# Performance work log

Hardware: AMD Instinct MI355X
Metric: run time of the kernel (lower is better)

Reference implementation:

```python
import math
import jax, jax.numpy as jnp
from jax import lax
import numpy as np

D_MODEL = 1024
BATCH = 32
SEQ = 256
DEPTH = 1
DEC_BATCH = 2
DEC_SEQ = 2048

GRID_W = 64
M_INNER = 2 * D_MODEL
M_HEADDIM = 64
M_HEADS = M_INNER // M_HEADDIM
M_GROUPS = 4
M_HPG = M_HEADS // M_GROUPS
M_STATE = 128
M_CONV = 5
M_CHUNK = 128
M_XBC = M_INNER + 2 * M_GROUPS * M_STATE
R_WIDTH = D_MODEL
R_HEADSIZE = 64
R_HEADS = R_WIDTH // R_HEADSIZE
R_DECAY_RANK = 64
R_ICLR_RANK = 64
R_GATE_RANK = 128
R_COLS = 3 * R_WIDTH + 2 * R_DECAY_RANK + 2 * R_ICLR_RANK + R_GATE_RANK
IN_COLS = M_INNER + M_XBC + 2 * M_HEADS + R_COLS + 2 * D_MODEL
D_FF = -(-8 * D_MODEL // (3 * 256)) * 256


def rmsnorm(x, w, eps=1e-6):
    xf = x.astype(jnp.float32)
    y = xf * lax.rsqrt(jnp.mean(xf * xf, axis=-1, keepdims=True) + eps)
    return (y * w).astype(x.dtype)


def centred_dwconv(x, w, b):
    pad = M_CONV // 2
    l = x.shape[1]
    xp = jnp.pad(x, ((0, 0), (pad, pad), (0, 0)))
    return b + sum(xp[:, i:i + l] * w[i] for i in range(M_CONV))


def qshift_seq(x):
    q = x.shape[-1] // 4
    prev = jnp.pad(x[:, :-1], ((0, 0), (1, 0), (0, 0)))
    nxt = jnp.pad(x[:, 1:], ((0, 0), (0, 1), (0, 0)))
    return jnp.concatenate([prev[..., :q], nxt[..., q:2 * q], prev[..., 2 * q:3 * q], nxt[..., 3 * q:]], axis=-1)


def qshift_grid(x):
    b, l, ch = x.shape
    rows = l // GRID_W
    g = x.reshape(b, rows, GRID_W, ch)
    q = ch // 4
    left = jnp.pad(g[:, :, :-1, :q], ((0, 0), (0, 0), (1, 0), (0, 0)))
    right = jnp.pad(g[:, :, 1:, q:2 * q], ((0, 0), (0, 0), (0, 1), (0, 0)))
    up = jnp.pad(g[:, :-1, :, 2 * q:3 * q], ((0, 0), (1, 0), (0, 0), (0, 0)))
    down = jnp.pad(g[:, 1:, :, 3 * q:], ((0, 0), (0, 1), (0, 0), (0, 0)))
    return jnp.concatenate([left, right, up, down], axis=-1).reshape(b, l, ch)


def segsum_exp(a):
    t = a.shape[-1]
    cs = jnp.cumsum(a, axis=-1)
    mask = jnp.tril(jnp.ones((t, t), dtype=bool))
    return jnp.exp(jnp.where(mask, cs[..., :, None] - cs[..., None, :], -jnp.inf))


def ssd_scan(x, dt, a, bm, cm, h0):
    b, l, _, p = x.shape
    nc = l // M_CHUNK
    xs = (x * dt[..., None]).reshape(b, nc, M_CHUNK, M_GROUPS, M_HPG, p)
    da = jnp.moveaxis((dt * a).reshape(b, nc, M_CHUNK, M_GROUPS, M_HPG), 2, -1)
    bc = bm.reshape(b, nc, M_CHUNK, M_GROUPS, M_STATE)
    cc = cm.reshape(b, nc, M_CHUNK, M_GROUPS, M_STATE)
    da_cs = jnp.cumsum(da, axis=-1)
    lmat = segsum_exp(da)
    cb = jnp.einsum('bclgn,bcsgn->bcgls', cc, bc)
    y_diag = jnp.einsum('bcgls,bcgels,bcsgep->bclgep', cb, lmat, xs)
    decay_states = jnp.exp(da_cs[..., -1:] - da_cs)
    states = jnp.einsum('bclgn,bcgel,bclgep->bcgepn', bc, decay_states, xs)
    h0g = h0.astype(jnp.float32).reshape(b, M_GROUPS, M_HPG, p, M_STATE)
    states = jnp.concatenate([h0g[:, None], states], axis=1)
    chunk_a = jnp.moveaxis(jnp.pad(da_cs[..., -1], ((0, 0), (1, 0), (0, 0), (0, 0))), 1, -1)
    decay_chunk = segsum_exp(chunk_a)
    new_states = jnp.einsum('bgezc,bcgepn->bzgepn', decay_chunk, states)
    prev_states, final = new_states[:, :-1], new_states[:, -1]
    y_off = jnp.einsum('bclgn,bcgepn,bcgel->bclgep', cc, prev_states, jnp.exp(da_cs))
    y = (y_diag + y_off).reshape(b, l, M_HEADS, p)
    return y, final.reshape(b, M_HEADS, p, M_STATE)


def mamba_branch(z, xbc, dt_raw, h0_f, h0_b, p):
    f32 = jnp.float32
    b, l, _ = z.shape
    xbc = jax.nn.silu(centred_dwconv(xbc, p['conv_w'], p['conv_b'])).astype(f32)
    xm, bm, cm = jnp.split(xbc, [M_INNER, M_INNER + M_GROUPS * M_STATE], axis=-1)
    xm = xm.reshape(b, l, M_HEADS, M_HEADDIM)
    bm = bm.reshape(b, l, M_GROUPS, M_STATE)
    cm = cm.reshape(b, l, M_GROUPS, M_STATE)
    dt = jax.nn.softplus(dt_raw.reshape(b, l, 2, M_HEADS).astype(f32) + p['dt_bias'].astype(f32))
    a = -jnp.exp(p['a_log'].astype(f32))
    y_f, hf = ssd_scan(xm, dt[:, :, 0], a[0], bm, cm, h0_f)
    y_b, hb = ssd_scan(xm[:, ::-1], dt[:, ::-1, 1], a[1], bm[:, ::-1], cm[:, ::-1], h0_b)
    y = y_f + y_b[:, ::-1] + p['d_skip'].astype(f32)[:, None] * xm
    y = y.reshape(b, l, M_INNER) * jax.nn.silu(z.astype(f32))
    yg = y.reshape(b, l, M_GROUPS, M_INNER // M_GROUPS)
    yg = yg * lax.rsqrt(jnp.mean(yg * yg, axis=-1, keepdims=True) + 1e-5)
    y = yg.reshape(b, l, M_INNER) * p['m_norm_w']
    return y.astype(z.dtype), hf, hb


def to_heads(t):
    return t.reshape(*t.shape[:-1], R_HEADS, R_HEADSIZE)


def wkv7_scan(r, w, k, v, kk, a, s0):
    def step(s, inp):
        rt, wt, kt, vt, kkt, at = inp
        sa = jnp.einsum('dbhij,dbhj->dbhi', s, -kkt)
        s = s * wt[..., None, :] + sa[..., None] * (kkt * at)[..., None, :] + vt[..., None] * kt[..., None, :]
        return s, jnp.einsum('dbhij,dbhj->dbhi', s, rt)
    xs = tuple(jnp.moveaxis(t, 2, 0) for t in (r, w, k, v, kk, a))
    s, y = lax.scan(step, s0, xs)
    return jnp.moveaxis(y, 0, 2), s


def rwkv_branch(rw, shifted, s0_f, s0_b, p):
    f32 = jnp.float32
    b, l, _ = rw.shape
    xx = (rw + p['mu_shift'] * (shifted - rw)).astype(f32)
    widths = [R_WIDTH, R_DECAY_RANK, R_DECAY_RANK, R_WIDTH, R_WIDTH, R_ICLR_RANK, R_ICLR_RANK, R_GATE_RANK]
    r, wlf, wlb, k, v, alf, alb, glo = jnp.split(xx, np.cumsum(widths)[:-1].tolist(), axis=-1)
    w_logit = p['w0'][:, None, None, :] + jnp.einsum('dblr,drc->dblc', jnp.tanh(jnp.stack([wlf, wlb])), p['w2'])
    decay = jnp.exp(-jnp.exp(-jax.nn.softplus(-w_logit.astype(f32)) - 0.5))
    a = jax.nn.sigmoid(p['a0'][:, None, None, :] + jnp.einsum('dblr,drc->dblc', jnp.stack([alf, alb]), p['a2'])).astype(f32)
    g = jax.nn.sigmoid(glo) @ p['g2']
    kk = to_heads(k * p['k_k'])
    kk = kk * lax.rsqrt(jnp.sum(kk * kk, axis=-1, keepdims=True) + 1e-12)
    k_dir = k[None] * (1 + (a - 1) * p['k_a'])
    rh, vh = to_heads(r), to_heads(v)
    both = lambda t: jnp.stack([t, t[:, ::-1]])
    per_dir = lambda t: jnp.stack([t[0], t[1][:, ::-1]])
    y, s = wkv7_scan(both(rh), to_heads(per_dir(decay)), to_heads(per_dir(k_dir)), both(vh), both(kk),
                     to_heads(per_dir(a)), jnp.stack([s0_f, s0_b]).astype(f32))
    y = y[0] + y[1][:, ::-1]
    mean = jnp.mean(y, axis=-1, keepdims=True)
    var = jnp.mean(jnp.square(y - mean), axis=-1, keepdims=True)
    yn = ((y - mean) * lax.rsqrt(var + 64e-5)).reshape(b, l, R_WIDTH) * p['lnx_w'] + p['lnx_b']
    k_mean = to_heads(0.5 * (k_dir[0] + k_dir[1]))
    bonus = jnp.sum(rh * k_mean * p['r_k'], axis=-1, keepdims=True) * vh
    out = (yn + bonus.reshape(b, l, R_WIDTH)) * g
    return out.astype(rw.dtype), s[0], s[1]


def trunk_layer(x, mod, on_grid, ssm_f, ssm_b, wkv_f, wkv_b, p):
    sh1, sc1, gt1, sh2, sc2, gt2 = jnp.split(mod, 6, axis=-1)
    h = rmsnorm(x, p['norm1_w']) * (1 + sc1) + sh1
    proj = h @ p['w_in']
    o1 = M_INNER
    o2 = o1 + M_XBC
    o3 = o2 + 2 * M_HEADS
    o4 = o3 + R_COLS
    z, xbc, dt_raw, rw, gates = jnp.split(proj, [o1, o2, o3, o4], axis=-1)
    y_m, ssm_f, ssm_b = mamba_branch(z, xbc, dt_raw, ssm_f, ssm_b, p)
    shifted = qshift_grid(rw) if on_grid else qshift_seq(rw)
    y_r, wkv_f, wkv_b = rwkv_branch(rw, shifted, wkv_f, wkv_b, p)
    g_m, g_r = jnp.split(jax.nn.sigmoid(gates), 2, axis=-1)
    mix = (g_m * (y_m @ p['w_m_out']) + g_r * (y_r @ p['w_r_out'])) @ p['w_o']
    x = x + gt1 * mix
    h = rmsnorm(x, p['norm2_w']) * (1 + sc2) + sh2
    gg, uu = jnp.split(h @ p['w_gu'], 2, axis=-1)
    x = x + gt2 * ((jax.nn.silu(gg) * uu) @ p['w_down'])
    return x, ssm_f, ssm_b, wkv_f, wkv_b


def setup_inputs(seed: int = 0) -> dict:
    key = jax.random.key(seed)
    ks = iter(jax.random.split(key, 48))
    D = D_MODEL

    def nrm(shape, scale):
        return scale * jax.random.normal(next(ks), shape, jnp.float32)

    def unif(shape, lo, hi):
        return jax.random.uniform(next(ks), shape, jnp.float32, lo, hi)

    dt0 = jnp.exp(unif((DEPTH, 2, M_HEADS), math.log(1e-3), math.log(1e-1)))
    dt_bias = dt0 + jnp.log(-jnp.expm1(-dt0))
    a_log = jnp.log(unif((DEPTH, 2, M_HEADS), 1.0, 16.0))
    return {
        'x_prompt': nrm((BATCH, SEQ, D), 1.0),
        'x_sample': nrm((DEC_BATCH, DEC_SEQ, D), 1.0),
        'state_ssm_fwd': nrm((DEC_BATCH, DEPTH, M_HEADS, M_HEADDIM, M_STATE), 0.1),
        'state_ssm_bwd': nrm((DEC_BATCH, DEPTH, M_HEADS, M_HEADDIM, M_STATE), 0.1),
        'state_wkv_fwd': nrm((DEC_BATCH, DEPTH, R_HEADS, R_HEADSIZE, R_HEADSIZE), 0.5),
        'state_wkv_bwd': nrm((DEC_BATCH, DEPTH, R_HEADS, R_HEADSIZE, R_HEADSIZE), 0.5),
        'c': nrm((DEC_BATCH, D), 1.0),
        'c_ctx': nrm((D,), 1.0),
        'norm1_w': 1.0 + nrm((DEPTH, D), 0.02),
        'norm2_w': 1.0 + nrm((DEPTH, D), 0.02),
        'w_ada': nrm((DEPTH, D, 6 * D), D ** -0.5),
        'b_ada': nrm((DEPTH, 6 * D), 0.02),
        'w_in': nrm((DEPTH, D, IN_COLS), D ** -0.5),
        'conv_w': nrm((DEPTH, M_CONV, M_XBC), M_CONV ** -0.5),
        'conv_b': nrm((DEPTH, M_XBC), 0.02),
        'dt_bias': dt_bias,
        'a_log': a_log,
        'd_skip': 1.0 + nrm((DEPTH, M_HEADS), 0.1),
        'm_norm_w': 1.0 + nrm((DEPTH, M_INNER), 0.02),
        'mu_shift': unif((DEPTH, R_COLS), 0.0, 1.0),
        'w0': -0.5 + nrm((DEPTH, 2, R_WIDTH), 0.5),
        'w2': nrm((DEPTH, 2, R_DECAY_RANK, R_WIDTH), R_DECAY_RANK ** -0.5),
        'a0': nrm((DEPTH, 2, R_WIDTH), 0.1),
        'a2': nrm((DEPTH, 2, R_ICLR_RANK, R_WIDTH), R_ICLR_RANK ** -0.5),
        'g2': nrm((DEPTH, R_GATE_RANK, R_WIDTH), R_GATE_RANK ** -0.5),
        'k_k': 0.85 + nrm((DEPTH, R_WIDTH), 0.05),
        'k_a': 1.0 + nrm((DEPTH, R_WIDTH), 0.05),
        'r_k': nrm((DEPTH, R_HEADS, R_HEADSIZE), 0.1),
        'lnx_w': 1.0 + nrm((DEPTH, R_WIDTH), 0.02),
# ... rest of the reference not shown
```

## Files before the change

kernel.hip:

```cpp
#include <hip/hip_runtime.h>
#include <hip/hip_cooperative_groups.h>
#include <hip/hip_fp16.h>
#include <cstdio>
#include <cstdint>
namespace cg = cooperative_groups;

#ifndef MULTI_LAUNCH
#define MULTI_LAUNCH 0
#endif

#define DI __device__ __forceinline__
typedef __attribute__((ext_vector_type(8))) short bf16x8;
typedef __attribute__((ext_vector_type(4))) float f32x4;
typedef unsigned short u16;

#ifndef STEP_MASK
#define STEP_MASK 0xffffff
#endif
constexpr int SM = STEP_MASK;
constexpr int TG = 4096;
constexpr int NTOK = 12288;
constexpr int NPAD = 10752;
constexpr int NTHR = 512;
constexpr int SMEM_BYTES = 133120;

constexpr size_t OFF_WIN = 0;
constexpr size_t OFF_WGU = OFF_WIN + (size_t)NPAD * 1024 * 2;
constexpr size_t OFF_WDOWN = OFF_WGU + (size_t)5632 * 1024 * 2;
constexpr size_t OFF_WMOUT = OFF_WDOWN + (size_t)1024 * 2816 * 2;
constexpr size_t OFF_WROUT = OFF_WMOUT + (size_t)1024 * 2048 * 2;
constexpr size_t OFF_WO = OFF_WROUT + (size_t)1024 * 1024 * 2;
constexpr size_t OFF_W2T = OFF_WO + (size_t)1024 * 1024 * 2;
constexpr size_t OFF_A2T = OFF_W2T + 262144;
constexpr size_t OFF_G2T = OFF_A2T + 262144;
constexpr size_t OFF_MOD = OFF_G2T + 262144;
constexpr size_t OFF_GRP = OFF_MOD + 73728;
constexpr size_t OFF_Z = OFF_GRP;
constexpr size_t OFF_GATE = OFF_Z + (size_t)TG * 2048 * 2;
constexpr size_t OFF_XBC = OFF_GATE + (size_t)TG * 2048 * 2;
constexpr size_t OFF_WK = OFF_XBC + (size_t)TG * 3072 * 2;
constexpr size_t OFF_GR = OFF_WK + (size_t)TG * 16 * 1024;
constexpr size_t OFF_DT = OFF_GR + (size_t)TG * 1024 * 2;
constexpr size_t OFF_TL = OFF_DT + (size_t)TG * 64 * 4;
constexpr size_t OFF_SG = OFF_TL + (size_t)TG * 256 * 2;
constexpr size_t OFF_R = OFF_SG + (size_t)TG * 128 * 2;
constexpr size_t OFF_H1 = OFF_R;
constexpr size_t OFF_XBCRAW = OFF_H1 + (size_t)TG * 1024 * 2;
constexpr size_t OFF_RW = OFF_XBCRAW + (size_t)TG * 3072 * 2;
constexpr size_t OFF_SYF = OFF_R;
constexpr size_t OFF_SYB = OFF_SYF + (size_t)TG * 2048 * 2;
constexpr size_t OFF_WYF = OFF_SYB + (size_t)TG * 2048 * 2;
constexpr size_t OFF_WYB = OFF_WYF + (size_t)TG * 1024 * 2;
constexpr size_t OFF_YM = OFF_WYB + (size_t)TG * 1024 * 2;
constexpr size_t OFF_YR = OFF_YM + (size_t)TG * 2048 * 2;
constexpr size_t OFF_END = OFF_YR + (size_t)TG * 1024 * 2;
constexpr size_t OFF_U = OFF_XBC;
constexpr size_t OFF_H2 = OFF_GRP;
constexpr size_t OFF_ACT = OFF_H2 + (size_t)NTOK * 1024 * 2;

constexpr size_t OUT_SSMF = 12582912;
constexpr size_t OUT_SSMB = OUT_SSMF + 8388608;
constexpr size_t OUT_WKVF = OUT_SSMB + 8388608;
constexpr size_t OUT_WKVB = OUT_WKVF + 2097152;

struct Params {
  const float *x_prompt, *x_sample, *ssm_f, *ssm_b, *wkv_f, *wkv_b, *c, *c_ctx, *norm1_w, *norm2_w,
      *w_ada, *b_ada, *w_in, *conv_w, *conv_b, *dt_bias, *a_log, *d_skip, *m_norm_w, *mu_shift, *w0,
      *w2, *a0, *a2, *g2, *k_k, *k_a, *r_k, *lnx_w, *lnx_b, *w_m_out, *w_r_out, *w_o, *w_gu, *w_down,
      *final_norm_w;
  float* out;
  char* ws;
  int step_lo, step_hi;
};

DI int get_tid() {
  int t = threadIdx.x;
  asm volatile("" : "+v"(t));
  return t;
}
DI u16 f2bf(float f) {
  unsigned u = __float_as_uint(f);
  u += 0x7fffu + ((u >> 16) & 1u);
  return (u16)(u >> 16);
}
DI float bf2f(u16 h) { return __uint_as_float(((unsigned)h) << 16); }
DI float siluf(float x) { return x / (1.f + __expf(-x)); }
DI float sigm(float x) { return 1.f / (1.f + __expf(-x)); }
DI float wave_sum(float v) {
#pragma unroll
  for (int o = 32; o > 0; o >>= 1) v += __shfl_xor(v, o);
  return v;
}
DI unsigned pack2(float a, float b) { return (unsigned)f2bf(a) | ((unsigned)f2bf(b) << 16); }
DI int mrow_of(int tok) { return tok < 8192 ? 0 : 1 + ((tok - 8192) >> 11); }

DI void gemm_load(const int tid, const u16* A, int lda, const u16* B, int ldb, int k0, uint4 (&ra)[4], uint4 (&rb)[2]) {
#pragma unroll
  for (int i = 0; i < 4; ++i) {
    int idx = tid + i * 512;
    int row = idx >> 3, ch = idx & 7;
    ra[i] = *(const uint4*)(A + (size_t)row * lda + k0 + ch * 8);
  }
#pragma unroll
  for (int i = 0; i < 2; ++i) {
    int idx = tid + i * 512;
    int row = idx >> 3, ch = idx & 7;
    rb[i] = *(const uint4*)(B + (size_t)row * ldb + k0 + ch * 8);
  }
}
DI void gemm_store_lds(const int tid, char* sA, char* sB, const uint4 (&ra)[4], const uint4 (&rb)[2]) {
#pragma unroll
  for (int i = 0; i < 4; ++i) {
    int idx = tid + i * 512;
    int row = idx >> 3, ch = idx & 7;
    *(uint4*)(sA + row * 128 + ((ch ^ ((row >> 1) & 7)) << 4)) = ra[i];
  }
#pragma unroll
  for (int i = 0; i < 2; ++i) {
    int idx = tid + i * 512;
    int row = idx >> 3, ch = idx & 7;
    *(uint4*)(sB + row * 128 + ((ch ^ ((row >> 1) & 7)) << 4)) = rb[i];
  }
}
DI void gemm_compute(const char* sA, const char* sB, f32x4 (&acc)[4][4], int wm, int wn, int lane) {
#pragma unroll
  for (int kk = 0; kk < 2; ++kk) {
    bf16x8 a[4], b[4];
    const int ch = kk * 4 + (lane >> 4);
#pragma unroll
    for (int mf = 0; mf < 4; ++mf) {
      int row = wm * 64 + mf * 16 + (lane & 15);
      a[mf] = *(const bf16x8*)(sA + row * 128 + ((ch ^ ((row >> 1) & 7)) << 4));
    }
#pragma unroll
    for (int nf = 0; nf < 4; ++nf) {
      int row = wn * 64 + nf * 16 + (lane & 15);
      b[nf] = *(const bf16x8*)(sB + row * 128 + ((ch ^ ((row >> 1) & 7)) << 4));
    }
#pragma unroll
    for (int mf = 0; mf < 4; ++mf)
#pragma unroll
      for (int nf = 0; nf < 4; ++nf)
        acc[mf][nf] = __builtin_amdgcn_mfma_f32_16x16x32_bf16(a[mf], b[nf], acc[mf][nf], 0, 0, 0);
  }
}
DI void gemm_acc(const u16* A, int lda, const u16* B, int ldb, int K, f32x4 (&acc)[4][4], char* smem) {
  const int tid = get_tid(), lane = tid & 63, wave = tid >> 6;
  const int wm = wave >> 1, wn = wave & 1;
  char* sA0 = smem;
  char* sB0 = smem + 32768;
  char* sA1 = smem + 49152;
  char* sB1 = smem + 81920;
  uint4 ra[4], rb[2];
  const int nk = K >> 6;
  gemm_load(tid, A, lda, B, ldb, 0, ra, rb);
  gemm_store_lds(tid, sA0, sB0, ra, rb);
  __syncthreads();
  for (int kt = 0; kt < nk; ++kt) {
    const bool more = (kt + 1 < nk);
    if (more) gemm_load(tid, A, lda, B, ldb, (kt + 1) * 64, ra, rb);
    if (kt & 1) gemm_compute(sA1, sB1, acc, wm, wn, lane);
    else gemm_compute(sA0, sB0, acc, wm, wn, lane);
    if (more) {
      if (kt & 1) gemm_store_lds(tid, sA0, sB0, ra, rb);
      else gemm_store_lds(tid, sA1, sB1, ra, rb);
    }
    __syncthreads();
  }
}
DI void zero_acc(f32x4 (&acc)[4][4]) {
#pragma unroll
  for (int i = 0; i < 4; ++i)
#pragma unroll
    for (int j = 0; j < 4; ++j) acc[i][j] = f32x4{0.f, 0.f, 0.f, 0.f};
}

template <int MODE>
__device__ __forceinline__ void convT(const float* __restrict__ src, int K, int N, u16* __restrict__ dst, char* smem) {
  float* tile = (float*)smem;
  const int tid = get_tid();
  const int KT = K >> 6, NT = N >> 6;
  for (int t = blockIdx.x; t < KT * NT; t += gridDim.x) {
    int kt = t % KT, nt = t / KT;
#pragma unroll
    for (int i = 0; i < 8; ++i) {
      int idx = tid + i * 512;
      int r = idx >> 6, cc = idx & 63;
      tile[r * 65 + cc] = src[(size_t)(kt * 64 + r) * N + nt * 64 + cc];
    }
    __syncthreads();
    int n = tid >> 3, kc = tid & 7;
    unsigned w[4];
#pragma unroll
    for (int j = 0; j < 4; ++j)
      w[j] = pack2(tile[(kc * 8 + 2 * j) * 65 + n], tile[(kc * 8 + 2 * j + 1) * 65 + n]);
    int ng = nt * 64 + n;
    int row = ng;
    if (MODE == 1) {
      int isu = ng >= 2816;
      int nn = ng - isu * 2816;
      int j = nn >> 6, c2 = nn & 63;
      row = j * 128 + (c2 >> 5) * 64 + isu * 32 + (c2 & 31);
    }
    *(uint4*)(dst + (size_t)row * K + kt * 64 + kc * 8) = uint4{w[0], w[1], w[2], w[3]};
    __syncthreads();
  }
}

__device__ __forceinline__ void step_prep(const Params& p, char* smem) {
  const int tid = get_tid();
  char* ws = p.ws;
  {
    float* red = (float*)smem;
    float* mod = (float*)(ws + OFF_MOD);
    for (int item = blockIdx.x; item < 192; item += gridDim.x) {
      int c4 = tid & 7, kl = tid >> 3;
      float acc[12];
#pragma unroll
      for (int i = 0; i < 12; ++i) acc[i] = 0.f;
      for (int k = kl; k < 1024; k += 64) {
        float4 w = *(const float4*)(p.w_ada + (size_t)k * 6144 + item * 32 + c4 * 4);
        float s0 = siluf(p.c_ctx[k]), s1 = siluf(p.c[k]), s2 = siluf(p.c[1024 + k]);
        acc[0] += s0 * w.x; acc[1] += s0 * w.y; acc[2] += s0 * w.z; acc[3] += s0 * w.w;
        acc[4] += s1 * w.x; acc[5] += s1 * w.y; acc[6] += s1 * w.z; acc[7] += s1 * w.w;
        acc[8] += s2 * w.x; acc[9] += s2 * w.y; acc[10] += s2 * w.z; acc[11] += s2 * w.w;
      }
#pragma unroll
      for (int i = 0; i < 12; ++i) red[(kl * 8 + c4) * 12 + i] = acc[i];
      __syncthreads();
      if (tid < 96) {
        int cond = tid >> 5, col = tid & 31;
        int cc4 = col >> 2, e = col & 3;
        float s = 0.f;
        for (int k = 0; k < 64; ++k) s += red[(k * 8 + cc4) * 12 + cond * 4 + e];
        int n = item * 32 + col;
        mod[cond * 6144 + n] = s + p.b_ada[n];
      }
      __syncthreads();
    }
  }
  convT<0>(p.w_in, 1024, 10688, (u16*)(ws + OFF_WIN), smem);
  convT<1>(p.w_gu, 1024, 5632, (u16*)(ws + OFF_WGU), smem);
  convT<0>(p.w_down, 2816, 1024, (u16*)(ws + OFF_WDOWN), smem);
  convT<0>(p.w_m_out, 2048, 1024, (u16*)(ws + OFF_WMOUT), smem);
  convT<0>(p.w_r_out, 1024, 1024, (u16*)(ws + OFF_WROUT), smem);
  convT<0>(p.w_o, 1024, 1024, (u16*)(ws + OFF_WO), smem);
  convT<0>(p.w2, 64, 1024, (u16*)(ws + OFF_W2T), smem);
  convT<0>(p.w2 + 65536, 64, 1024, (u16*)(ws + OFF_W2T) + 65536, smem);
  convT<0>(p.a2, 64, 1024, (u16*)(ws + OFF_A2T), smem);
  convT<0>(p.a2 + 65536, 64, 1024, (u16*)(ws + OFF_A2T) + 65536, smem);
  convT<0>(p.g2, 128, 1024, (u16*)(ws + OFF_G2T), smem);
  {
    uint4* z = (uint4*)(ws + OFF_WIN + (size_t)10688 * 1024 * 2);
    for (int i = blockIdx.x * NTHR + tid; i < 8192; i += gridDim.x * NTHR) z[i] = uint4{0, 0, 0, 0};
  }
}

template <int WHICH>
__device__ __forceinline__ void step_norm(const Params& p, int g) {
  const int tid = get_tid(), lane = tid & 63, wave = tid >> 6;
  const float* mod = (const float*)(p.ws + OFF_MOD);
  const int nrows = WHICH == 0 ? TG : NTOK;
  u16* dst = (u16*)(p.ws + (WHICH == 0 ? OFF_H1 : OFF_H2));
  const float* nw = WHICH == 0 ? p.norm1_w : p.norm2_w;
  for (int r = blockIdx.x * 8 + wave; r < nrows; r += gridDim.x * 8) {
    int tok = WHICH == 0 ? g * TG + r : r;
    const float* xr;
    if (WHICH == 0) xr = tok < 8192 ? p.x_prompt + (size_t)tok * 1024 : p.x_sample + (size_t)(tok - 8192) * 1024;
    else xr = p.out + (size_t)tok * 1024;
    const float* mr = mod + mrow_of(tok) * 6144 + (WHICH == 0 ? 0 : 3072);
    float4 v[4];
    float ss = 0.f;
#pragma unroll
    for (int i = 0; i < 4; ++i) {
      v[i] = ((const float4*)xr)[i * 64 + lane];
      ss += v[i].x * v[i].x + v[i].y * v[i].y + v[i].z * v[i].z + v[i].w * v[i].w;
    }
    ss = wave_sum(ss);
    float rinv = rsqrtf(ss * (1.f / 1024.f) + 1e-6f);
#pragma unroll
    for (int i = 0; i < 4; ++i) {
      int col = (i * 64 + lane) * 4;
      float4 w4 = *(const float4*)(nw + col);
      float4 sh = *(const float4*)(mr + col);
      float4 sc = *(const float4*)(mr + 1024 + col);
      float h0 = v[i].x * rinv * w4.x * (1.f + sc.x) + sh.x;
      float h1 = v[i].y * rinv * w4.y * (1.f + sc.y) + sh.y;
      float h2 = v[i].z * rinv * w4.z * (1.f + sc.z) + sh.z;
      float h3 = v[i].w * rinv * w4.w * (1.f + sc.w) + sh.w;
      *(uint2*)(dst + (size_t)r * 1024 + col) = uint2{pack2(h0, h1), pack2(h2, h3)};
    }
  }
}

__device__ __forceinline__ void step_gemm1(const Params& p, char* smem) {
  char* ws = p.ws;
  const int tid = get_tid(), lane = tid & 63, wave = tid >> 6;
  const int wm = wave >> 1, wn = wave & 1;
  const u16* A = (const u16*)(ws + OFF_H1);
  const u16* Bt = (const u16*)(ws + OFF_WIN);
  u16* zb = (u16*)(ws + OFF_Z);
  u16* xr = (u16*)(ws + OFF_XBCRAW);
  float* dtb = (float*)(ws + OFF_DT);
  u16* rwb = (u16*)(ws + OFF_RW);
  u16* gb = (u16*)(ws + OFF_GATE);
  for (int t = blockIdx.x; t < 16 * 84; t += gridDim.x) {
    int mt = t & 15, nt = t >> 4;
    f32x4 acc[4][4];
    zero_acc(acc);
    gemm_acc(A + (size_t)mt * 256 * 1024, 1024, Bt + (size_t)nt * 128 * 1024, 1024, 1024, acc, smem);
    int nw0 = nt * 128 + wn * 64;
    if (nw0 >= 10688) continue;
#pragma unroll
    for (int mf = 0; mf < 4; ++mf)
#pragma unroll
      for (int nf = 0; nf < 4; ++nf)
#pragma unroll
        for (int j = 0; j < 4; ++j) {
          if (nf == 0 && j == 0) asm volatile("" ::: "memory");
          int m = mt * 256 + wm * 64 + mf * 16 + (lane >> 4) * 4 + j;
          int n = nw0 + nf * 16 + (lane & 15);
          float v = acc[mf][nf][j];
          if (nw0 < 2048) zb[(size_t)m * 2048 + n] = f2bf(v);
          else if (nw0 < 5120) xr[(size_t)m * 3072 + (n - 2048)] = f2bf(v);
          else if (nw0 < 5184) dtb[(size_t)m * 64 + (n - 5120)] = v;
          else if (nw0 < 8640) rwb[(size_t)m * 3456 + (n - 5184)] = f2bf(v);
          else gb[(size_t)m * 2048 + (n - 8640)] = f2bf(v);
        }
  }
}

__device__ __forceinline__ void step_cr1(const Params& p, int g) {
  char* ws = p.ws;
  const int tid = get_tid(), lane = tid & 63, wave = tid >> 6;
  const int Ls = g < 2 ? 256 : 2048;
  {
    const u16* xr = (const u16*)(ws + OFF_XBCRAW);
    u16* xo = (u16*)(ws + OFF_XBC);
    for (int idx = blockIdx.x * NTHR + tid; idx < TG * 384; idx += gridDim.x * NTHR) {
      int r = idx / 384, cc = idx - r * 384;
      int pos = r & (Ls - 1);
      float s[8];
      {
        float4 b0 = *(const float4*)(p.conv_b + cc * 8), b1 = *(const float4*)(p.conv_b + cc * 8 + 4);
        s[0] = b0.x; s[1] = b0.y; s[2] = b0.z; s[3] = b0.w; s[4] = b1.x; s[5] = b1.y; s[6] = b1.z; s[7] = b1.w;
      }
#pragma unroll
      for (int i = 0; i < 5; ++i) {
        int pp = pos + i - 2;
        if (pp >= 0 && pp < Ls) {
          uint4 u = *(const uint4*)(xr + (size_t)(r + i - 2) * 3072 + cc * 8);
          float4 w0 = *(const float4*)(p.conv_w + i * 3072 + cc * 8), w1 = *(const float4*)(p.conv_w + i * 3072 + cc * 8 + 4);
          s[0] += bf2f(u.x & 0xffff) * w0.x; s[1] += bf2f(u.x >> 16) * w0.y;
          s[2] += bf2f(u.y & 0xffff) * w0.z; s[3] += bf2f(u.y >> 16) * w0.w;
          s[4] += bf2f(u.z & 0xffff) * w1.x; s[5] += bf2f(u.z >> 16) * w1.y;
          s[6] += bf2f(u.w & 0xffff) * w1.z; s[7] += bf2f(u.w >> 16) * w1.w;
        }
      }
#pragma unroll
      for (int e = 0; e < 8; ++e) s[e] = siluf(s[e]);
      *(uint4*)(xo + (size_t)r * 3072 + cc * 8) = uint4{pack2(s[0], s[1]), pack2(s[2], s[3]), pack2(s[4], s[5]), pack2(s[6], s[7])};
    }
  }
  {
    const u16* rw = (const u16*)(ws + OFF_RW);
    __half* wk = (__half*)(ws + OFF_WK);
    u16* tl = (u16*)(ws + OFF_TL);
    u16* sg = (u16*)(ws + OFF_SG);
    const bool grid = (g == 2);
    for (int r = blockIdx.x * 8 + wave; r < TG; r += gridDim.x * 8) {
      int pos = r & (Ls - 1);
      for (int it = 0; it < 54; ++it) {
        int c = it * 64 + lane;
        float cur = bf2f(rw[(size_t)r * 3456 + c]);
        int q = c / 864;
        int dr;
        bool ok;
        if (!grid) {
          if (q & 1) { dr = 1; ok = pos < Ls - 1; } else { dr = -1; ok = pos > 0; }
        } else {
          if (q == 0) { dr = -1; ok = (pos & 63) != 0; }
          else if (q == 1) { dr = 1; ok = (pos & 63) != 63; }
          else if (q == 2) { dr = -64; ok = pos >= 64; }
          else { dr = 64; ok = pos < Ls - 64; }
        }
        float sh = ok ? bf2f(rw[(size_t)(r + dr) * 3456 + c]) : 0.f;
        float xx = cur + p.mu_shift[c] * (sh - cur);
        if (it < 16) {
          wk[((size_t)(r * 16 + it) * 8 + 0) * 64 + lane] = __float2half(xx);
        } else if (it == 16) {
          tl[(size_t)r * 256 + lane] = f2bf(tanhf(xx));
        } else if (it == 17) {
          tl[(size_t)r * 256 + 64 + lane] = f2bf(tanhf(xx));
        } else if (it < 34) {
          int h = it - 18;
          float kk = xx * p.k_k[h * 64 + lane];
          float ss = wave_sum(kk * kk);
// ... 374 lines not shown
    __half2 h1 = *reinterpret_cast<__half2*>(&u.y);
    float2 f0 = __half22float2(h0), f1 = __half22float2(h1);
    o[0] = f0.x; o[1] = f0.y; o[2] = f1.x; o[3] = f1.y;
  };
  auto stage_store = [&](int buf) {
    float r_[4], v_[4], k_[4], nkk_[4], w_[4], a_[4];
    unpack4(rg[0], r_); unpack4(rg[1], v_); unpack4(rg[2], k_); unpack4(rg[3], nkk_); unpack4(rg[4], w_); unpack4(rg[5], a_);
    float b_[4], kd_[4];
#pragma unroll
    for (int e = 0; e < 4; ++e) {
      b_[e] = -nkk_[e] * a_[e];
      kd_[e] = k_[e] * (1.f + (a_[e] - 1.f) * ka[e]);
    }
    float* dst = stage + ((size_t)((buf * 2 + lslot) * 16 + lstep) * 6) * 64 + sub * 4;
    *(float4*)(dst + 0 * 64) = float4{nkk_[0], nkk_[1], nkk_[2], nkk_[3]};
    *(float4*)(dst + 1 * 64) = float4{w_[0], w_[1], w_[2], w_[3]};
    *(float4*)(dst + 2 * 64) = float4{b_[0], b_[1], b_[2], b_[3]};
    *(float4*)(dst + 3 * 64) = float4{kd_[0], kd_[1], kd_[2], kd_[3]};
    *(float4*)(dst + 4 * 64) = float4{r_[0], r_[1], r_[2], r_[3]};
    *(float4*)(dst + 5 * 64) = float4{v_[0], v_[1], v_[2], v_[3]};
  };
  prefetch(0);
  stage_store(0);
  __syncthreads();
  for (int tb = 0; tb < ntb; ++tb) {
    const bool more = tb + 1 < ntb;
    if (more) prefetch(tb + 1);
    if (act) {
      const float* sb = stage + ((size_t)(((tb & 1) * 2 + slot) * 16) * 6) * 64;
      for (int st = 0; st < 16; ++st) {
        const float* v6 = sb + st * 384 + jg * 16;
        float nkk[16], w[16], bb[16], kd[16], rr[16];
#pragma unroll
        for (int q = 0; q < 4; ++q) {
          float4 t0 = *(const float4*)(v6 + 0 * 64 + q * 4);
          nkk[q * 4] = t0.x; nkk[q * 4 + 1] = t0.y; nkk[q * 4 + 2] = t0.z; nkk[q * 4 + 3] = t0.w;
          float4 t1 = *(const float4*)(v6 + 1 * 64 + q * 4);
          w[q * 4] = t1.x; w[q * 4 + 1] = t1.y; w[q * 4 + 2] = t1.z; w[q * 4 + 3] = t1.w;
          float4 t2 = *(const float4*)(v6 + 2 * 64 + q * 4);
          bb[q * 4] = t2.x; bb[q * 4 + 1] = t2.y; bb[q * 4 + 2] = t2.z; bb[q * 4 + 3] = t2.w;
          float4 t3 = *(const float4*)(v6 + 3 * 64 + q * 4);
          kd[q * 4] = t3.x; kd[q * 4 + 1] = t3.y; kd[q * 4 + 2] = t3.z; kd[q * 4 + 3] = t3.w;
          float4 t4 = *(const float4*)(v6 + 4 * 64 + q * 4);
          rr[q * 4] = t4.x; rr[q * 4 + 1] = t4.y; rr[q * 4 + 2] = t4.z; rr[q * 4 + 3] = t4.w;
        }
        float vi = sb[st * 384 + 5 * 64 + row];
        float sa = 0.f;
#pragma unroll
        for (int c = 0; c < 16; ++c) sa += S[c] * nkk[c];
        sa += dpp_xor1(sa);
        sa += dpp_xor2(sa);
        float y = 0.f;
#pragma unroll
        for (int c = 0; c < 16; ++c) {
          S[c] = S[c] * w[c] + (sa * bb[c] + vi * kd[c]);
          y += S[c] * rr[c];
        }
        y += dpp_xor1(y);
        y += dpp_xor2(y);
        if (jg == 0) ylds[(slot * 16 + st) * 64 + row] = y;
      }
    }
    __syncthreads();
    if (more) stage_store((tb + 1) & 1);
    if (lact) {
      int s = tb * 16 + lstep;
      int pos = ld ? Ls - 1 - s : s;
      int r = lb * Ls + pos;
      float4 yv = *(const float4*)(ylds + (lslot * 16 + lstep) * 64 + sub * 4);
      *(uint2*)(yout + (size_t)r * 1024 + lh * 64 + sub * 4) = uint2{pack2(yv.x, yv.y), pack2(yv.z, yv.w)};
    }
    __syncthreads();
  }
  if (g < 2 && act) {
    float* so = p.out + (d ? OUT_WKVB : OUT_WKVF) + ((size_t)((g * 16 + b) * 16 + h) * 64 + row) * 64 + jg * 16;
#pragma unroll
    for (int c = 0; c < 16; ++c) so[c] = S[c];
  }
}

__device__ __forceinline__ void step_scan(const Params& p, char* smem, int g) {
  const int G = gridDim.x;
  if (g < 2) {
    if (SM & 8192) for (int ch = blockIdx.x; ch < 1024; ch += G) ssd_chain(p, smem, g, ch);
    if (SM & 16384) for (int it = blockIdx.x; it < 256; it += G) wkv_pair(p, smem, g, it * 2, 2);
  } else {
    if (SM & 8192) for (int ch = blockIdx.x; ch < 128; ch += G) ssd_chain(p, smem, g, ch);
    if (SM & 16384) for (int it = (G - 1 - blockIdx.x); it < 64; it += G) wkv_pair(p, smem, g, it, 1);
  }
}

__device__ __forceinline__ void step_fin(const Params& p, int g) {
  char* ws = p.ws;
  const int tid = get_tid(), lane = tid & 63, wave = tid >> 6;
  const int gw = blockIdx.x * 8 + wave, nw = gridDim.x * 8;
  {
    const u16* yf = (const u16*)(ws + OFF_SYF);
    const u16* yb = (const u16*)(ws + OFF_SYB);
    const u16* xbc = (const u16*)(ws + OFF_XBC);
    const u16* zb = (const u16*)(ws + OFF_Z);
    u16* ym = (u16*)(ws + OFF_YM);
    for (int it = gw; it < TG * 4; it += nw) {
      int r = it >> 2, gq = it & 3;
      int ch = gq * 512 + lane * 8;
      uint4 a = *(const uint4*)(yf + (size_t)r * 2048 + ch);
      uint4 b = *(const uint4*)(yb + (size_t)r * 2048 + ch);
      uint4 x = *(const uint4*)(xbc + (size_t)r * 3072 + ch);
      uint4 z = *(const uint4*)(zb + (size_t)r * 2048 + ch);
      float dsk = p.d_skip[ch >> 6];
      unsigned aw[4] = {a.x, a.y, a.z, a.w}, bw[4] = {b.x, b.y, b.z, b.w}, xw[4] = {x.x, x.y, x.z, x.w}, zw[4] = {z.x, z.y, z.z, z.w};
      float y[8];
      float ss = 0.f;
#pragma unroll
      for (int e = 0; e < 8; ++e) {
        int sh = (e & 1) * 16;
        float yy = bf2f((u16)(aw[e >> 1] >> sh)) + bf2f((u16)(bw[e >> 1] >> sh)) + dsk * bf2f((u16)(xw[e >> 1] >> sh));
        yy *= siluf(bf2f((u16)(zw[e >> 1] >> sh)));
        y[e] = yy;
        ss += yy * yy;
      }
      ss = wave_sum(ss);
      float rinv = rsqrtf(ss * (1.f / 512.f) + 1e-5f);
      float4 w0 = *(const float4*)(p.m_norm_w + ch), w1 = *(const float4*)(p.m_norm_w + ch + 4);
      *(uint4*)(ym + (size_t)r * 2048 + ch) =
          uint4{pack2(y[0] * rinv * w0.x, y[1] * rinv * w0.y), pack2(y[2] * rinv * w0.z, y[3] * rinv * w0.w),
                pack2(y[4] * rinv * w1.x, y[5] * rinv * w1.y), pack2(y[6] * rinv * w1.z, y[7] * rinv * w1.w)};
    }
  }
  {
    const u16* yf = (const u16*)(ws + OFF_WYF);
    const u16* yb = (const u16*)(ws + OFF_WYB);
    const __half* wk = (const __half*)(ws + OFF_WK);
    const u16* gr = (const u16*)(ws + OFF_GR);
    u16* yr = (u16*)(ws + OFF_YR);
    for (int it = gw; it < TG * 16; it += nw) {
      int r = it >> 4, h = it & 15;
      int c = h * 64 + lane;
      float y = bf2f(yf[(size_t)r * 1024 + c]) + bf2f(yb[(size_t)r * 1024 + c]);
      float mean = wave_sum(y) * (1.f / 64.f);
      float dy = y - mean;
      float var = wave_sum(dy * dy) * (1.f / 64.f);
      float yn = dy * rsqrtf(var + 64e-5f) * p.lnx_w[c] + p.lnx_b[c];
      const __half* rec = wk + ((size_t)(r * 16 + h) * 8) * 64 + lane;
      float rr = __half2float(rec[0]), vv = __half2float(rec[64]), kk = __half2float(rec[128]);
      float af = __half2float(rec[5 * 64]), ab = __half2float(rec[7 * 64]);
      float kmean = kk * (1.f + (0.5f * (af + ab) - 1.f) * p.k_a[c]);
      float bs = wave_sum(rr * kmean * p.r_k[c]);
      float o = (yn + bs * vv) * bf2f(gr[(size_t)r * 1024 + c]);
      yr[(size_t)r * 1024 + c] = f2bf(o);
    }
  }
}

__device__ __forceinline__ void step_outproj(const Params& p, char* smem) {
  char* ws = p.ws;
  const int tid = get_tid(), lane = tid & 63, wave = tid >> 6;
  const int wm = wave >> 1, wn = wave & 1;
  const u16* ym = (const u16*)(ws + OFF_YM);
  const u16* yr = (const u16*)(ws + OFF_YR);
  const u16* gb = (const u16*)(ws + OFF_GATE);
  u16* U = (u16*)(ws + OFF_U);
  for (int t = blockIdx.x; t < 128; t += gridDim.x) {
    int mt = t & 15, nt = t >> 4;
    f32x4 acc[4][4];
    zero_acc(acc);
    gemm_acc(ym + (size_t)mt * 256 * 2048, 2048, (const u16*)(ws + OFF_WMOUT) + (size_t)nt * 128 * 2048, 2048, 2048, acc, smem);
#pragma unroll
    for (int mf = 0; mf < 4; ++mf)
#pragma unroll
      for (int nf = 0; nf < 4; ++nf)
#pragma unroll
        for (int j = 0; j < 4; ++j) {
          if (nf == 0 && j == 0) asm volatile("" ::: "memory");
          int m = mt * 256 + wm * 64 + mf * 16 + (lane >> 4) * 4 + j;
          int n = nt * 128 + wn * 64 + nf * 16 + (lane & 15);
          U[(size_t)m * 1024 + n] = f2bf(sigm(bf2f(gb[(size_t)m * 2048 + n])) * acc[mf][nf][j]);
        }
  }
  for (int t = blockIdx.x; t < 128; t += gridDim.x) {
    int mt = t & 15, nt = t >> 4;
    f32x4 acc[4][4];
    zero_acc(acc);
    gemm_acc(yr + (size_t)mt * 256 * 1024, 1024, (const u16*)(ws + OFF_WROUT) + (size_t)nt * 128 * 1024, 1024, 1024, acc, smem);
#pragma unroll
    for (int mf = 0; mf < 4; ++mf)
#pragma unroll
      for (int nf = 0; nf < 4; ++nf)
#pragma unroll
        for (int j = 0; j < 4; ++j) {
          if (nf == 0 && j == 0) asm volatile("" ::: "memory");
          int m = mt * 256 + wm * 64 + mf * 16 + (lane >> 4) * 4 + j;
          int n = nt * 128 + wn * 64 + nf * 16 + (lane & 15);
          float v = bf2f(U[(size_t)m * 1024 + n]) + sigm(bf2f(gb[(size_t)m * 2048 + 1024 + n])) * acc[mf][nf][j];
          U[(size_t)m * 1024 + n] = f2bf(v);
        }
  }
}

__device__ __forceinline__ void step_wo(const Params& p, char* smem, int g) {
  char* ws = p.ws;
  const int tid = get_tid(), lane = tid & 63, wave = tid >> 6;
  const int wm = wave >> 1, wn = wave & 1;
  const u16* U = (const u16*)(ws + OFF_U);
  const float* mod = (const float*)(ws + OFF_MOD);
  for (int t = blockIdx.x; t < 128; t += gridDim.x) {
    int mt = t & 15, nt = t >> 4;
    f32x4 acc[4][4];
    zero_acc(acc);
    gemm_acc(U + (size_t)mt * 256 * 1024, 1024, (const u16*)(ws + OFF_WO) + (size_t)nt * 128 * 1024, 1024, 1024, acc, smem);
#pragma unroll
    for (int mf = 0; mf < 4; ++mf)
#pragma unroll
      for (int nf = 0; nf < 4; ++nf)
#pragma unroll
        for (int j = 0; j < 4; ++j) {
          if (nf == 0 && j == 0) asm volatile("" ::: "memory");
          int m = mt * 256 + wm * 64 + mf * 16 + (lane >> 4) * 4 + j;
          int n = nt * 128 + wn * 64 + nf * 16 + (lane & 15);
          int tok = g * TG + m;
          const float* xr = tok < 8192 ? p.x_prompt + (size_t)tok * 1024 : p.x_sample + (size_t)(tok - 8192) * 1024;
          float gt1 = mod[mrow_of(tok) * 6144 + 2048 + n];
          p.out[(size_t)tok * 1024 + n] = xr[n] + gt1 * acc[mf][nf][j];
        }
  }
}

__device__ __forceinline__ void step_gu(const Params& p, char* smem) {
  char* ws = p.ws;
  const int tid = get_tid(), lane = tid & 63, wave = tid >> 6;
  const int wm = wave >> 1, wn = wave & 1;
  const u16* H2 = (const u16*)(ws + OFF_H2);
  u16* act = (u16*)(ws + OFF_ACT);
  for (int t = blockIdx.x; t < 48 * 44; t += gridDim.x) {
    int mt = t % 48, nt = t / 48;
    f32x4 acc[4][4];
    zero_acc(acc);
    gemm_acc(H2 + (size_t)mt * 256 * 1024, 1024, (const u16*)(ws + OFF_WGU) + (size_t)nt * 128 * 1024, 1024, 1024, acc, smem);
#pragma unroll
    for (int mf = 0; mf < 4; ++mf)
#pragma unroll
      for (int nf = 0; nf < 2; ++nf)
#pragma unroll
        for (int j = 0; j < 4; ++j) {
          if (nf == 0 && j == 0) asm volatile("" ::: "memory");
          int m = mt * 256 + wm * 64 + mf * 16 + (lane >> 4) * 4 + j;
          int n = nt * 64 + wn * 32 + nf * 16 + (lane & 15);
          float gg = acc[mf][nf][j], uu = acc[mf][nf + 2][j];
          act[(size_t)m * 2816 + n] = f2bf(siluf(gg) * uu);
        }
  }
}

__device__ __forceinline__ void step_down(const Params& p, char* smem) {
  char* ws = p.ws;
  const int tid = get_tid(), lane = tid & 63, wave = tid >> 6;
  const int wm = wave >> 1, wn = wave & 1;
  const u16* act = (const u16*)(ws + OFF_ACT);
  const float* mod = (const float*)(ws + OFF_MOD);
  for (int t = blockIdx.x; t < 48 * 8; t += gridDim.x) {
    int mt = t % 48, nt = t / 48;
    f32x4 acc[4][4];
    zero_acc(acc);
    gemm_acc(act + (size_t)mt * 256 * 2816, 2816, (const u16*)(ws + OFF_WDOWN) + (size_t)nt * 128 * 2816, 2816, 2816, acc, smem);
#pragma unroll
    for (int mf = 0; mf < 4; ++mf)
#pragma unroll
      for (int nf = 0; nf < 4; ++nf)
#pragma unroll
        for (int j = 0; j < 4; ++j) {
          if (nf == 0 && j == 0) asm volatile("" ::: "memory");
          int m = mt * 256 + wm * 64 + mf * 16 + (lane >> 4) * 4 + j;
          int n = nt * 128 + wn * 64 + nf * 16 + (lane & 15);
          float gt2 = mod[mrow_of(m) * 6144 + 5120 + n];
          p.out[(size_t)m * 1024 + n] += gt2 * acc[mf][nf][j];
        }
  }
}

__device__ __forceinline__ void step_final(const Params& p) {
  const int tid = get_tid(), lane = tid & 63, wave = tid >> 6;
  for (int r = blockIdx.x * 8 + wave; r < NTOK; r += gridDim.x * 8) {
    float* xr = p.out + (size_t)r * 1024;
    float4 v[4];
    float ss = 0.f;
#pragma unroll
    for (int i = 0; i < 4; ++i) {
      v[i] = ((const float4*)xr)[i * 64 + lane];
      ss += v[i].x * v[i].x + v[i].y * v[i].y + v[i].z * v[i].z + v[i].w * v[i].w;
    }
    ss = wave_sum(ss);
    float rinv = rsqrtf(ss * (1.f / 1024.f) + 1e-6f);
#pragma unroll
    for (int i = 0; i < 4; ++i) {
      float4 w4 = ((const float4*)p.final_norm_w)[i * 64 + lane];
      ((float4*)xr)[i * 64 + lane] = float4{v[i].x * rinv * w4.x, v[i].y * rinv * w4.y, v[i].z * rinv * w4.z, v[i].w * rinv * w4.w};
    }
  }
}

constexpr int NSTEPS = 29;

__global__ void __launch_bounds__(NTHR) mega(Params p) {
  __shared__ __attribute__((aligned(16))) char smem[SMEM_BYTES];
  for (int step = p.step_lo; step <= p.step_hi; ++step) {
    if (step == 0) { if (SM & 1) step_prep(p, smem); }
    else if (step <= 24) {
      int g = (step - 1) >> 3, s = (step - 1) & 7;
      switch (s) {
        case 0: if (SM & 2) step_norm<0>(p, g); break;
        case 1: if (SM & 4) step_gemm1(p, smem); break;
        case 2: if (SM & 8) step_cr1(p, g); break;
        case 3: if (SM & 16) step_r2(p, smem); break;
        case 4: if (SM & 32) step_scan(p, smem, g); break;
        case 5: if (SM & 64) step_fin(p, g); break;
        case 6: if (SM & 128) step_outproj(p, smem); break;
        default: if (SM & 256) step_wo(p, smem, g); break;
      }
    } else if (step == 25) { if (SM & 512) step_norm<1>(p, 0); }
    else if (step == 26) { if (SM & 1024) step_gu(p, smem); }
    else if (step == 27) { if (SM & 2048) step_down(p, smem); }
    else { if (SM & 4096) step_final(p); }
    if (step < p.step_hi) {
#if !MULTI_LAUNCH
      cg::this_grid().sync();
#endif
    }
  }
}

extern "C" void kernel_launch(void* const* d_in, const int* in_sizes, int n_in, void* d_out, int out_size,
                              void* d_ws, size_t ws_size, hipStream_t stream) {
  Params p{};
  const float** pp = (const float**)&p;
  for (int i = 0; i < 36; ++i) pp[i] = (const float*)d_in[i];
  p.out = (float*)d_out;
  p.ws = (char*)d_ws;
  if (ws_size < OFF_END) fprintf(stderr, "workspace too small: %zu < %zu\n", ws_size, (size_t)OFF_END);
#if MULTI_LAUNCH
  for (int s = 0; s < NSTEPS; ++s) {
    p.step_lo = s;
    p.step_hi = s;
    hipLaunchKernelGGL(mega, dim3(256), dim3(NTHR), 0, stream, p);
  }
#else
  static int grid_blocks = 0;
  if (!grid_blocks) {
    int dev = 0, cus = 0, per_cu = 0;
    hipGetDevice(&dev);
    hipDeviceGetAttribute(&cus, hipDeviceAttributeMultiprocessorCount, dev);
    hipOccupancyMaxActiveBlocksPerMultiprocessor(&per_cu, mega, NTHR, 0);
    if (per_cu < 1) per_cu = 1;
    if (per_cu > 1) per_cu = 1;
    grid_blocks = cus * per_cu;
  }
  p.step_lo = 0;
  p.step_hi = NSTEPS - 1;
  void* args[] = {&p};
  hipError_t e = hipLaunchCooperativeKernel((void*)mega, dim3(grid_blocks), dim3(NTHR), args, 0, stream);
  if (e != hipSuccess) fprintf(stderr, "cooperative launch failed: %s (grid %d)\n", hipGetErrorString(e), grid_blocks);
#endif
}
```

Before: 5.423 ms.

## Replace cooperative grid sync with hierarchical XCD-aware atomic barrier

```diff
diff --git a/kernel.hip b/kernel.hip
--- a/kernel.hip
+++ b/kernel.hip
@@ -18,11 +18,19 @@
 #define STEP_MASK 0xffffff
 #endif
 constexpr int SM = STEP_MASK;
+#ifndef REPEAT_MASK
+#define REPEAT_MASK 0
+#endif
+#ifndef XSYNC
+#define XSYNC 0
+#endif
+constexpr int RM = REPEAT_MASK;
 constexpr int TG = 4096;
 constexpr int NTOK = 12288;
 constexpr int NPAD = 10752;
 constexpr int NTHR = 512;
 constexpr int SMEM_BYTES = 133120;
+constexpr int XCD_BAR_WORDS_C = 3456;
 
 constexpr size_t OFF_WIN = 0;
 constexpr size_t OFF_WGU = OFF_WIN + (size_t)NPAD * 1024 * 2;
@@ -54,6 +62,8 @@
 constexpr size_t OFF_YM = OFF_WYB + (size_t)TG * 1024 * 2;
 constexpr size_t OFF_YR = OFF_YM + (size_t)TG * 2048 * 2;
 constexpr size_t OFF_END = OFF_YR + (size_t)TG * 1024 * 2;
+constexpr size_t OFF_BAR = OFF_END;
+constexpr size_t WS_NEED = OFF_BAR + XCD_BAR_WORDS_C * 4;
 constexpr size_t OFF_U = OFF_XBC;
 constexpr size_t OFF_H2 = OFF_GRP;
 constexpr size_t OFF_ACT = OFF_H2 + (size_t)NTOK * 1024 * 2;
@@ -93,6 +103,69 @@
 }
 DI unsigned pack2(float a, float b) { return (unsigned)f2bf(a) | ((unsigned)f2bf(b) << 16); }
 DI int mrow_of(int tok) { return tok < 8192 ? 0 : 1 + ((tok - 8192) >> 11); }
+
+
+#define XB_TMO      128
+#define XB_XCNT(j)  (256  + 64 * (j))
+#define XB_XSUB(j)  (1280 + 64 * (j))
+#define XB_XGEN(j)  (2304 + 64 * (j))
+#define XB_TOP      3328
+#define XB_TOPGEN   3392
+#define XCD_BAR_WORDS 3456
+#define XB_SPIN_CAP (1u << 22)
+#define LAS __attribute__((address_space(3)))
+DI unsigned xb_ld(unsigned* p) { return __hip_atomic_load(p, __ATOMIC_RELAXED, __HIP_MEMORY_SCOPE_AGENT); }
+DI unsigned xb_add(unsigned* p, unsigned v) { return __hip_atomic_fetch_add(p, v, __ATOMIC_RELAXED, __HIP_MEMORY_SCOPE_AGENT); }
+DI unsigned xb_xcc_id() { return (unsigned)__builtin_amdgcn_s_getreg((3 << 11) | 20) & 0xFu; }
+#define XB_SPIN(cond, bar) do { unsigned _sp = 0; while (cond) { __builtin_amdgcn_s_sleep(1); \
+    if ((++_sp & 255u) == 0u) { if (xb_ld(&(bar)[XB_TMO])) break; if (_sp > XB_SPIN_CAP) { atomicAdd(&(bar)[XB_TMO], 1u); break; } } } } while (0)
+struct XcdBarrier { unsigned* bar; unsigned x; volatile LAS unsigned* st; };
+DI XcdBarrier xcd_barrier_post(unsigned* bar, volatile LAS unsigned* st) {
+  XcdBarrier b; b.bar = bar; b.x = xb_xcc_id(); b.st = st;
+  if (threadIdx.x == 0) (void)xb_add(&bar[XB_XCNT(b.x)], 1u);
+  return b;
+}
+DI void xcd_barrier_complete(unsigned* bar, unsigned x, unsigned& nloc, unsigned& nx) {
+  const unsigned G = gridDim.x * gridDim.y * gridDim.z;
+  unsigned sum, cnt, mine, sp = 0u;
+  for (;;) {
+    sum = 0u; cnt = 0u; mine = 0u;
+#pragma unroll
+    for (unsigned j = 0; j < 16; ++j) { const unsigned c = xb_ld(&bar[XB_XCNT(j)]); sum += c; cnt += (c > 0u) ? 1u : 0u; mine = (j == x) ? c : mine; }
+    if (sum == G) break;
+    __builtin_amdgcn_s_sleep(1);
+    if ((++sp & 255u) == 0u) { if (xb_ld(&bar[XB_TMO])) break; if (sp > XB_SPIN_CAP) { atomicAdd(&bar[XB_TMO], 1u); break; } }
+  }
+  nloc = mine > 0u ? mine : 1u; nx = cnt > 0u ? cnt : 1u;
+}
+DI void xcd_barrier(const XcdBarrier& b) {
+  asm volatile("s_waitcnt vmcnt(0)" ::: "memory");
+  __syncthreads();
+  if (threadIdx.x == 0) {
+    unsigned* bar = b.bar;
+    __builtin_amdgcn_s_waitcnt(0);
+    unsigned nloc = b.st[0], nx = b.st[1];
+    if (nloc == 0u) { xcd_barrier_complete(bar, b.x, nloc, nx); b.st[0] = nloc; b.st[1] = nx; }
+    const unsigned old = xb_add(&bar[XB_XSUB(b.x)], 1u);
+    const unsigned gen = old / nloc;
+    if (old + 1u == (gen + 1u) * nloc) {
+      __builtin_amdgcn_fence(__ATOMIC_RELEASE, "agent");
+      asm volatile("s_waitcnt vmcnt(0)" ::: "memory");
+      const unsigned og = xb_add(&bar[XB_TOP], 1u);
+      const unsigned tg = og / nx;
+      if (og + 1u == (tg + 1u) * nx) xb_add(&bar[XB_TOPGEN], 1u);
+      else XB_SPIN(xb_ld(&bar[XB_TOPGEN]) == tg, bar);
+      __builtin_amdgcn_fence(__ATOMIC_ACQUIRE, "agent");
+      xb_add(&bar[XB_XGEN(b.x)], 1u);
+      asm volatile("s_waitcnt vmcnt(0)" ::: "memory");
+    } else {
+      XB_SPIN(xb_ld(&bar[XB_XGEN(b.x)]) == gen, bar);
+      __builtin_amdgcn_fence(__ATOMIC_ACQUIRE, "agent");
+      asm volatile("s_waitcnt vmcnt(0)" ::: "memory");
+    }
+  }
+  __syncthreads();
+}
 
 DI void gemm_load(const int tid, const u16* A, int lda, const u16* B, int ldb, int k0, uint4 (&ra)[4], uint4 (&rb)[2]) {
 #pragma unroll
@@ -1073,7 +1146,15 @@
 
 __global__ void __launch_bounds__(NTHR) mega(Params p) {
   __shared__ __attribute__((aligned(16))) char smem[SMEM_BYTES];
+#if !MULTI_LAUNCH
+  if (threadIdx.x == 0) *(uint4*)(smem + SMEM_BYTES - 16) = uint4{0u, 0u, 0u, 0u};
+  __syncthreads();
+  XcdBarrier xb = xcd_barrier_post((unsigned*)(p.ws + OFF_BAR), (volatile LAS unsigned*)(smem + SMEM_BYTES - 16));
+#endif
   for (int step = p.step_lo; step <= p.step_hi; ++step) {
+    const int scode = step == 0 ? 0 : (step <= 24 ? 1 + ((step - 1) & 7) : step - 16);
+    const int reps = ((RM >> scode) & 1) ? 2 : 1;
+    for (int rep = 0; rep < reps; ++rep)
     if (step == 0) { if (SM & 1) step_prep(p, smem); }
     else if (step <= 24) {
       int g = (step - 1) >> 3, s = (step - 1) & 7;
@@ -1093,7 +1174,8 @@
     else { if (SM & 4096) step_final(p); }
     if (step < p.step_hi) {
 #if !MULTI_LAUNCH
-      cg::this_grid().sync();
+      if (step == p.step_lo) cg::this_grid().sync();
+      else for (int xs = 0; xs < 1 + XSYNC; ++xs) xcd_barrier(xb);
 #endif
     }
   }
@@ -1106,7 +1188,7 @@
   for (int i = 0; i < 36; ++i) pp[i] = (const float*)d_in[i];
   p.out = (float*)d_out;
   p.ws = (char*)d_ws;
-  if (ws_size < OFF_END) fprintf(stderr, "workspace too small: %zu < %zu\n", ws_size, (size_t)OFF_END);
+  if (ws_size < WS_NEED) fprintf(stderr, "workspace too small: %zu < %zu\n", ws_size, (size_t)WS_NEED);
 #if MULTI_LAUNCH
   for (int s = 0; s < NSTEPS; ++s) {
     p.step_lo = s;
@@ -1127,6 +1209,7 @@
   p.step_lo = 0;
   p.step_hi = NSTEPS - 1;
   void* args[] = {&p};
+  hipMemsetAsync((char*)d_ws + OFF_BAR, 0, XCD_BAR_WORDS_C * 4, stream);
   hipError_t e = hipLaunchCooperativeKernel((void*)mega, dim3(grid_blocks), dim3(NTHR), args, 0, stream);
   if (e != hipSuccess) fprintf(stderr, "cooperative launch failed: %s (grid %d)\n", hipGetErrorString(e), grid_blocks);
 #endif
```

Measured after the change: 4.843 ms. 1.12x faster.
